# Kernel optimization log

Measured on AMD Instinct MI355X. Metric: run time of the kernel, lower is better.

Reference implementation:

```python
"""Hybrid bidirectional encoder trunk: DEPTH post-norm DeepNorm layers applied to two request batches that share one set of weights.

Each layer:
  x <- LN(alpha * x + W_out @ concat(A(x), B(x), C(x)))
  x <- LN(alpha * x + SwiGLU(x))
A single combined input projection feeds three parallel head groups:
  A: chunked spatial gating (gMLP SGU), 4 channel groups x 64, full 128x128 position mixing inside each 128-token chunk
  B: differential attention, 4 heads (q/k: 2 x 64 per head, v: 128 per head), ALiBi |t-s| penalty on both softmax maps
  C: 2-D neighbourhood attention on a GRID_W-wide token grid, 4 heads x 64, window min(8,ROWS) x 16, learned 2-D relative bias
Inputs:  x_prompt (BATCH, SEQ, D_MODEL), x_sample (DEC_BATCH, DEC_SEQ, D_MODEL), then the weights
Outputs: (y_prompt (BATCH, SEQ, D_MODEL), y_sample (DEC_BATCH, DEC_SEQ, D_MODEL))
"""
import math
import jax
import jax.numpy as jnp
from jax import lax
import numpy as np

D_MODEL = 1024
BATCH = 8
SEQ = 2048
DEPTH = 2
DEC_BATCH = 16
DEC_SEQ = 4096

HEAD_DIM = 64
A_GROUPS = 4
A_WIDTH = A_GROUPS * HEAD_DIM
CHUNK = 128
B_HEADS = 4
B_WIDTH = B_HEADS * 2 * HEAD_DIM
C_HEADS = 4
C_WIDTH = C_HEADS * HEAD_DIM
MIX_WIDTH = A_WIDTH + B_WIDTH + C_WIDTH
IN_WIDTH = 2 * A_WIDTH + 3 * B_WIDTH + 3 * C_WIDTH
GRID_W = 64
NA_ROWS_MAX = 8
NA_COLS = 16
RPB_ROWS = 2 * NA_ROWS_MAX - 1
RPB_COLS = 2 * NA_COLS - 1
D_FF = ((8 * D_MODEL // 3 + 255) // 256) * 256
DEEPNORM_ALPHA = (2 * DEPTH) ** 0.25
DEEPNORM_BETA = (8 * DEPTH) ** -0.25
LN_EPS = 1e-5
Q_BLOCK = 128


def layer_norm(x, g, b):
    xf = x.astype(jnp.float32)
    mu = jnp.mean(xf, axis=-1, keepdims=True)
    xc = xf - mu
    var = jnp.mean(jnp.square(xc), axis=-1, keepdims=True)
    return (xc * lax.rsqrt(var + LN_EPS) * g + b).astype(x.dtype)


def rms_norm(x, g):
    xf = x.astype(jnp.float32)
    ms = jnp.mean(jnp.square(xf), axis=-1, keepdims=True)
    return (xf * lax.rsqrt(ms + LN_EPS) * g).astype(x.dtype)


def split_projection(h):
    sizes = [A_WIDTH, A_WIDTH, B_WIDTH, B_WIDTH, B_WIDTH, C_WIDTH, C_WIDTH, C_WIDTH]
    idx = np.cumsum(sizes)[:-1].tolist()
    return jnp.split(h, idx, axis=-1)


def spatial_gating(u, v, ln_g, ln_b, w_s, b_s):
    bsz, s, _ = u.shape
    v = layer_norm(v, ln_g, ln_b)
    vc = v.reshape(bsz, s // CHUNK, CHUNK, A_GROUPS, HEAD_DIM)
    mixed = jnp.einsum('gts,bnsgc->bntgc', w_s, vc) + jnp.transpose(b_s)[None, None, :, :, None]
    return u * mixed.reshape(bsz, s, A_WIDTH)


def differential_attention(q, k, v, lam, lam_init, subln_g):
    bsz, s = q.shape[0], q.shape[1]
    nb = s // Q_BLOCK
    scale = HEAD_DIM ** -0.5
    slopes = jnp.exp2(-8.0 * jnp.arange(1, B_HEADS + 1, dtype=jnp.float32) / B_HEADS)
    kpos = jnp.arange(s)
    qb = jnp.transpose((q * scale).reshape(bsz, nb, Q_BLOCK, B_HEADS, 2, HEAD_DIM), (1, 0, 2, 3, 4, 5))

    def block(args):
        qi, i = args
        sc = jnp.einsum('bqhcd,bkhcd->bchqk', qi, k, preferred_element_type=jnp.float32)
        qpos = i * Q_BLOCK + jnp.arange(Q_BLOCK)
        dist = jnp.abs(qpos[:, None] - kpos[None, :]).astype(jnp.float32)
        p = jax.nn.softmax(sc - slopes[:, None, None] * dist, axis=-1)
        attn = p[:, 0] - lam * p[:, 1]
        return jnp.einsum('bhqk,bkhe->bqhe', attn.astype(v.dtype), v)

    out = lax.map(block, (qb, jnp.arange(nb)))
    out = jnp.transpose(out, (1, 0, 2, 3, 4)).reshape(bsz, s, B_HEADS, 2 * HEAD_DIM)
    out = rms_norm(out, subln_g) * (1.0 - lam_init)
    return out.reshape(bsz, s, B_WIDTH)


def neighbourhood_attention(q, k, v, rpb):
    bsz, s = q.shape[0], q.shape[1]
    rows = s // GRID_W
    wr = min(NA_ROWS_MAX, rows)
    wc = NA_COLS
    scale = HEAD_DIM ** -0.5
    qg = jnp.transpose((q * scale).reshape(bsz, rows, GRID_W, C_HEADS, HEAD_DIM), (1, 0, 2, 3, 4))
    kg = k.reshape(bsz, rows, GRID_W, C_HEADS, HEAD_DIM)
    vg = v.reshape(bsz, rows, GRID_W, C_HEADS, HEAD_DIM)
    col = jnp.arange(GRID_W)
    col_start = jnp.clip(col - wc // 2, 0, GRID_W - wc)
    key_cols = col_start[:, None] + jnp.arange(wc)[None, :]
    col_off = key_cols - col[:, None] + (NA_COLS - 1)

    def row_block(args):
        qr, r = args
        r_start = jnp.clip(r - wr // 2, 0, rows - wr)
        kr = lax.dynamic_slice_in_dim(kg, r_start, wr, axis=1)
        vr = lax.dynamic_slice_in_dim(vg, r_start, wr, axis=1)
        kn = kr[:, :, key_cols]
        vn = vr[:, :, key_cols]
        row_off = r_start + jnp.arange(wr) - r + (NA_ROWS_MAX - 1)
        bias = rpb[:, row_off[:, None, None], col_off[None, :, :]]
        sc = jnp.einsum('bqhd,biqjhd->bhqij', qr, kn, preferred_element_type=jnp.float32)
        sc = sc + jnp.transpose(bias, (0, 2, 1, 3)).astype(jnp.float32)[None]
        p = jax.nn.softmax(sc.reshape(bsz, C_HEADS, GRID_W, wr * wc), axis=-1)
        p = p.reshape(bsz, C_HEADS, GRID_W, wr, wc)
        return jnp.einsum('bhqij,biqjhd->bqhd', p.astype(vn.dtype), vn)

    out = lax.map(row_block, (qg, jnp.arange(rows)))
    return jnp.transpose(out, (1, 0, 2, 3, 4)).reshape(bsz, s, C_WIDTH)


def token_mix(x, layer, w_in, w_out, a_ln_g, a_ln_b, a_w_s, a_b_s, lq1, lk1, lq2, lk2, subln_g, rpb):
    bsz, s, _ = x.shape
    h = x @ w_in
    a_u, a_v, b_q, b_k, b_v, c_q, c_k, c_v = split_projection(h)
    out_a = spatial_gating(jax.nn.gelu(a_u), jax.nn.gelu(a_v), a_ln_g, a_ln_b, a_w_s, a_b_s)
    lam_init = 0.8 - 0.6 * math.exp(-0.3 * layer)
    lam = (jnp.exp(jnp.sum(lq1.astype(jnp.float32) * lk1.astype(jnp.float32)))
           - jnp.exp(jnp.sum(lq2.astype(jnp.float32) * lk2.astype(jnp.float32))) + lam_init)
    out_b = differential_attention(
        b_q.reshape(bsz, s, B_HEADS, 2, HEAD_DIM),
        b_k.reshape(bsz, s, B_HEADS, 2, HEAD_DIM),
        b_v.reshape(bsz, s, B_HEADS, 2 * HEAD_DIM),
        lam, lam_init, subln_g)
    out_c = neighbourhood_attention(
        c_q.reshape(bsz, s, C_HEADS, HEAD_DIM),
        c_k.reshape(bsz, s, C_HEADS, HEAD_DIM),
        c_v.reshape(bsz, s, C_HEADS, HEAD_DIM), rpb)
    return jnp.concatenate([out_a, out_b, out_c], axis=-1) @ w_out


def swiglu(x, w_gate, w_up, w_down):
    return (jax.nn.silu(x @ w_gate) * (x @ w_up)) @ w_down


def trunk(x, w_in, w_out, a_ln_g, a_ln_b, a_w_s, a_b_s, b_lambda_q1, b_lambda_k1, b_lambda_q2,
          b_lambda_k2, b_subln_g, c_rpb, w_gate, w_up, w_down, ln_g, ln_b):
    for l in range(DEPTH):
        mix = token_mix(x, l, w_in[l], w_out[l], a_ln_g[l], a_ln_b[l], a_w_s[l], a_b_s[l],
                        b_lambda_q1[l], b_lambda_k1[l], b_lambda_q2[l], b_lambda_k2[l],
                        b_subln_g[l], c_rpb[l])
        x = layer_norm(DEEPNORM_ALPHA * x + mix, ln_g[l, 0], ln_b[l, 0])
        x = layer_norm(DEEPNORM_ALPHA * x + swiglu(x, w_gate[l], w_up[l], w_down[l]), ln_g[l, 1], ln_b[l, 1])
    return x


def setup_inputs(seed: int = 0) -> dict:
    key = jax.random.key(seed)
    ks = jax.random.split(key, 20)
    f32 = jnp.float32

    def nrm(k, shape, scale):
        return jax.random.normal(k, shape, f32) * scale

    x_prompt = nrm(ks[0], (BATCH, SEQ, D_MODEL), 1.0)
    x_sample = nrm(ks[1], (DEC_BATCH, DEC_SEQ, D_MODEL), 1.0)
    col_scale = jnp.concatenate([
        jnp.ones((2 * A_WIDTH + 2 * B_WIDTH,), f32),
        jnp.full((B_WIDTH,), DEEPNORM_BETA, f32),
        jnp.ones((2 * C_WIDTH,), f32),
        jnp.full((C_WIDTH,), DEEPNORM_BETA, f32)])
    w_in = nrm(ks[2], (DEPTH, D_MODEL, IN_WIDTH), D_MODEL ** -0.5) * col_scale
    w_out = nrm(ks[3], (DEPTH, MIX_WIDTH, D_MODEL), MIX_WIDTH ** -0.5 * DEEPNORM_BETA)
    a_ln_g = 1.0 + nrm(ks[4], (DEPTH, A_WIDTH), 0.02)
    a_ln_b = nrm(ks[5], (DEPTH, A_WIDTH), 0.02)
    a_w_s = nrm(ks[6], (DEPTH, A_GROUPS, CHUNK, CHUNK), CHUNK ** -0.5)
    a_b_s = 1.0 + nrm(ks[7], (DEPTH, A_GROUPS, CHUNK), 0.02)
    b_lambda_q1 = nrm(ks[8], (DEPTH, HEAD_DIM), 0.1)
    b_lambda_k1 = nrm(ks[9], (DEPTH, HEAD_DIM), 0.1)
    b_lambda_q2 = nrm(ks[10], (DEPTH, HEAD_DIM), 0.1)
    b_lambda_k2 = nrm(ks[11], (DEPTH, HEAD_DIM), 0.1)
    b_subln_g = 1.0 + nrm(ks[12], (DEPTH, 2 * HEAD_DIM), 0.02)
    c_rpb = nrm(ks[13], (DEPTH, C_HEADS, RPB_ROWS, RPB_COLS), 0.02)
    w_gate = nrm(ks[14], (DEPTH, D_MODEL, D_FF), D_MODEL ** -0.5 * DEEPNORM_BETA)
    w_up = nrm(ks[15], (DEPTH, D_MODEL, D_FF), D_MODEL ** -0.5 * DEEPNORM_BETA)
    w_down = nrm(ks[16], (DEPTH, D_FF, D_MODEL), D_FF ** -0.5 * DEEPNORM_BETA)
    ln_g = 1.0 + nrm(ks[17], (DEPTH, 2, D_MODEL), 0.02)
    ln_b = nrm(ks[18], (DEPTH, 2, D_MODEL), 0.02)
    return {'x_prompt': x_prompt, 'x_sample': x_sample, 'w_in': w_in, 'w_out': w_out,
            'a_ln_g': a_ln_g, 'a_ln_b': a_ln_b, 'a_w_s': a_w_s, 'a_b_s': a_b_s,
            'b_lambda_q1': b_lambda_q1, 'b_lambda_k1': b_lambda_k1,
            'b_lambda_q2': b_lambda_q2, 'b_lambda_k2': b_lambda_k2,
            'b_subln_g': b_subln_g, 'c_rpb': c_rpb,
            'w_gate': w_gate, 'w_up': w_up, 'w_down': w_down,
            'ln_g': ln_g, 'ln_b': ln_b}


def reference(x_prompt, x_sample, w_in, w_out, a_ln_g, a_ln_b, a_w_s, a_b_s, b_lambda_q1, b_lambda_k1,
              b_lambda_q2, b_lambda_k2, b_subln_g, c_rpb, w_gate, w_up, w_down, ln_g, ln_b):
    y_prompt = trunk(x_prompt, w_in, w_out, a_ln_g, a_ln_b, a_w_s, a_b_s, b_lambda_q1, b_lambda_k1,
                     b_lambda_q2, b_lambda_k2, b_subln_g, c_rpb, w_gate, w_up, w_down, ln_g, ln_b)
    y_sample = trunk(x_sample, w_in, w_out, a_ln_g, a_ln_b, a_w_s, a_b_s, b_lambda_q1, b_lambda_k1,
                     b_lambda_q2, b_lambda_k2, b_subln_g, c_rpb, w_gate, w_up, w_down, ln_g, ln_b)
    return (y_prompt, y_sample)
```

## Files before the change

### kernel.hip

```cpp
#include <hip/hip_runtime.h>
#include <hip/hip_cooperative_groups.h>
#include <cstdio>
#include <cstdint>
namespace cg = cooperative_groups;

__device__ __forceinline__ int fresh_tid() { int t = threadIdx.x; asm volatile("" : "+v"(t)); return t; }
namespace pg8 {
#define PG8_LAS __attribute__((address_space(3)))
typedef unsigned short bf16_t;
typedef short bf16x8 __attribute__((ext_vector_type(8)));
typedef float f32x4 __attribute__((ext_vector_type(4)));
typedef unsigned u32x4 __attribute__((ext_vector_type(4)));
constexpr int BM = 256, BK = 64, HALF = 128, HTB = HALF * BK * 2  , STAGE_BYTES = 8 * HTB, NXCD = 8, WGM = 8;

__host__ __device__ __forceinline__ int lds_byte(int r, int c) { const int st = (r >> 4) * 2 + (c >> 5), rr = r & 15, cc = c & 31, ob = rr * 64 + cc * 2; return st * 1024 + (ob ^ (((ob >> 9) & 1) << 5)); }
__host__ __device__ __forceinline__ void stage_rc(int b, int& R, int& C) { const int st = b / 1024, sb = b % 1024, swz = sb ^ (((sb >> 9) & 1) << 5); R = (st >> 1) * 16 + swz / 64; C = (st & 1) * 32 + (swz % 64) / 2; }
__host__ __device__ __forceinline__ int perm32(int rho) { const int n = rho >> 4, i = rho & 15; return 8 * (i >> 2) + 4 * n + (i & 3); }

struct Unit { int pm, pn; };
struct Gemm { const bf16_t* A; const bf16_t* Bt; int M, N, K; };

struct StaticOrder {
    int nM, nN, nwg, G, c;
    __host__ __device__ void init(int M, int N, int G_, int c_) { nM = M / BM; nN = N / BM; nwg = nM * nN; G = G_; c = c_; }
// ... 180 lines not shown
struct EpiIn {
    static constexpr bool PERM = true, AFTER_DRAIN = false;
    bf16_t* O;
    __device__ __forceinline__ void operator()(const f32x4 (&acc)[2][2][4][2], const pg8::Unit& u, int wr, int wc, int fr, int fq) const {
        const int row0 = u.pm * 256 + wr * 64 + fr, col0 = u.pn * 256 + wc * 32 + 8 * fq;
        const bool dog = u.pn < 2;
        const float sc = (u.pn == 2 || u.pn == 3 || u.pn == 8) ? QSCALE : 1.0f;
#pragma unroll
        for (int ai = 0; ai < 2; ++ai)
#pragma unroll
            for (int m = 0; m < 4; ++m) {
                bf16_t* rowp = O + (size_t)(row0 + ai * 128 + m * 16) * INW + col0;
#pragma unroll
                for (int bj = 0; bj < 2; ++bj) {
                    f32x4 v0 = acc[ai][bj][m][0], v1 = acc[ai][bj][m][1];
                    if (dog) {
#pragma unroll
                        for (int e = 0; e < 4; ++e) { v0[e] = gelu_tanh(v0[e]); v1[e] = gelu_tanh(v1[e]); }
                    }
                    v0 = v0 * sc; v1 = v1 * sc;
                    u32x4 w; w.x = cvtpk(v0[0], v0[1]); w.y = cvtpk(v0[2], v0[3]); w.z = cvtpk(v1[0], v1[1]); w.w = cvtpk(v1[2], v1[3]);
                    *(u32x4*)(rowp + bj * 128) = w;
                }
            }
    }
};
struct EpiGU {
    static constexpr bool PERM = true, AFTER_DRAIN = false;
    bf16_t* O;
    __device__ __forceinline__ void operator()(const f32x4 (&acc)[2][2][4][2], const pg8::Unit& u, int wr, int wc, int fr, int fq) const {
        const int row0 = u.pm * 256 + wr * 64 + fr, col0 = u.pn * 128 + wc * 32 + 8 * fq;
#pragma unroll
        for (int ai = 0; ai < 2; ++ai)
#pragma unroll
            for (int m = 0; m < 4; ++m) {
                bf16_t* rowp = O + (size_t)(row0 + ai * 128 + m * 16) * FFW + col0;
                f32x4 h0, h1;
#pragma unroll
                for (int e = 0; e < 4; ++e) { h0[e] = silu_f(acc[ai][0][m][0][e]) * acc[ai][1][m][0][e]; h1[e] = silu_f(acc[ai][0][m][1][e]) * acc[ai][1][m][1][e]; }
                u32x4 w; w.x = cvtpk(h0[0], h0[1]); w.y = cvtpk(h0[2], h0[3]); w.z = cvtpk(h1[0], h1[1]); w.w = cvtpk(h1[2], h1[3]);
                *(u32x4*)rowp = w;
            }
    }
};
struct EpiRes {
    static constexpr bool PERM = false, AFTER_DRAIN = false;
    float* X;
    __device__ __forceinline__ void operator()(const f32x4 (&acc)[2][2][4][2], const pg8::Unit& u, int wr, int wc, int fr, int fq) const {
        float* base = X + (size_t)(u.pm * 256 + wr * 64 + fr) * DM + u.pn * 256 + wc * 32 + 4 * fq;
#pragma unroll
        for (int ai = 0; ai < 2; ++ai)
#pragma unroll
            for (int m = 0; m < 4; ++m) {
                float* p = base + (size_t)(ai * 128 + m * 16) * DM;
#pragma unroll
                for (int bj = 0; bj < 2; ++bj)
#pragma unroll
                    for (int n = 0; n < 2; ++n) {
                        const f32x4 s = *(const f32x4*)(p + bj * 128 + n * 16);
                        *(f32x4*)(p + bj * 128 + n * 16) = s * ALPHA + acc[ai][bj][m][n];
                    }
                asm volatile("" ::: "memory");
            }
    }
};

__device__ __forceinline__ void transpose_item(const float* W, int K, int N, bf16_t* WT, int mode, LAS float* scr, int item, int lane) {
    const int nblk = N / 32, kb = item / nblk, nb = item % nblk, k0 = 64 * kb, n0 = 32 * nb;
    const int rowbase = (mode == 0) ? n0 : (256 * (n0 / 128) + (n0 % 128) + (mode == 2 ? 128 : 0));
#pragma unroll 8
    for (int i = 0; i < 32; ++i) { const int kk = 2 * i + (lane >> 5); scr[kk * 33 + (lane & 31)] = W[(size_t)(k0 + kk) * N + n0 + (lane & 31)]; }
    asm volatile("s_waitcnt lgkmcnt(0)" ::: "memory");
    const int c = lane & 7;
#pragma unroll
    for (int j = 0; j < 4; ++j) {
        const int n = (lane >> 3) + 8 * j; const LAS float* s = scr + (8 * c) * 33 + n;
        u32x4 o; o.x = cvtpk(s[0 * 33], s[1 * 33]); o.y = cvtpk(s[2 * 33], s[3 * 33]); o.z = cvtpk(s[4 * 33], s[5 * 33]); o.w = cvtpk(s[6 * 33], s[7 * 33]);
        *(u32x4*)(WT + (size_t)(rowbase + n) * K + k0 + 8 * c) = o;
    }
    asm volatile("s_waitcnt lgkmcnt(0)" ::: "memory");
}

__device__ __forceinline__ void prologue(const Args& a, LAS unsigned char* lds) {
    const int tid = fresh_tid(), lane = tid & 63, wave = tid >> 6;
    const int G = gridDim.x, gw = blockIdx.x * 8 + wave, NGW = G * 8;
    LAS float* scr = (LAS float*)(lds + wave * 16384);
    constexpr int I_IN = 16 * 88, I_OUT = 16 * 32, I_G = 16 * 88, I_D = 44 * 32, I_L = I_IN + I_OUT + 2 * I_G + I_D;
    unsigned char* ws = a.ws;
    for (int it = gw; it < NLAYER * I_L; it += NGW) {
        const int l = it / I_L; int r = it % I_L;
        if (r < I_IN) { transpose_item(a.in[2] + (size_t)l * DM * INW, DM, INW, (bf16_t*)(ws + WS_WIN) + (size_t)l * INW * DM, 0, scr, r, lane); continue; } r -= I_IN;
        if (r < I_OUT) { transpose_item(a.in[3] + (size_t)l * DM * DM, DM, DM, (bf16_t*)(ws + WS_WOUT) + (size_t)l * DM * DM, 0, scr, r, lane); continue; } r -= I_OUT;
        if (r < I_G) { transpose_item(a.in[14] + (size_t)l * DM * FFW, DM, FFW, (bf16_t*)(ws + WS_WGU) + (size_t)l * 2 * FFW * DM, 1, scr, r, lane); continue; } r -= I_G;
        if (r < I_G) { transpose_item(a.in[15] + (size_t)l * DM * FFW, DM, FFW, (bf16_t*)(ws + WS_WGU) + (size_t)l * 2 * FFW * DM, 2, scr, r, lane); continue; } r -= I_G;
        transpose_item(a.in[16] + (size_t)l * FFW * DM, FFW, DM, (bf16_t*)(ws + WS_WD) + (size_t)l * DM * FFW, 0, scr, r, lane);
    }
    const int gt = blockIdx.x * 512 + tid, NGT = G * 512;
    for (int i = gt; i < 131072 / 4; i += NGT) {
        const f32x4 v = *(const f32x4*)(a.in[6] + (size_t)i * 4);
        u32x2 o; o.x = cvtpk(v[0], v[1]); o.y = cvtpk(v[2], v[3]);
        *(u32x2*)((bf16_t*)(ws + WS_WSB) + (size_t)i * 4) = o;
    }
    bf16_t* XB = (bf16_t*)(ws + WS_XB);
    for (int i = gt; i < T_TOK * DM / 8; i += NGT) {
        const size_t e = (size_t)i * 8;
        const float* src = (e < (size_t)T_PROMPT * DM) ? (a.in[0] + e) : (a.in[1] + (e - (size_t)T_PROMPT * DM));
        const f32x4 v0 = *(const f32x4*)src, v1 = *(const f32x4*)(src + 4);
        u32x4 o; o.x = cvtpk(v0[0], v0[1]); o.y = cvtpk(v0[2], v0[3]); o.z = cvtpk(v1[0], v1[1]); o.w = cvtpk(v1[2], v1[3]);
        *(u32x4*)(XB + e) = o;
        *(f32x4*)(a.out + e) = v0; *(f32x4*)(a.out + e + 4) = v1;
    }
}

__device__ __forceinline__ void ln_phase(float* X, bf16_t* XB, const float* g, const float* b, bool write_b) {
    const int tid = fresh_tid(), lane = tid & 63, wave = tid >> 6;
    const int gw = blockIdx.x * 8 + wave, NGW = gridDim.x * 8;
    f32x4 gv[4], bv[4];
#pragma unroll
    for (int j = 0; j < 4; ++j) { gv[j] = *(const f32x4*)(g + 4 * lane + 256 * j); bv[j] = *(const f32x4*)(b + 4 * lane + 256 * j); }
    for (int row = gw; row < T_TOK; row += NGW) {
        float* xr = X + (size_t)row * DM + 4 * lane;
        f32x4 v[4]; float s = 0.f;
#pragma unroll
        for (int j = 0; j < 4; ++j) { v[j] = *(const f32x4*)(xr + 256 * j); s += (v[j][0] + v[j][1]) + (v[j][2] + v[j][3]); }
        const float mean = wave_sum(s) * (1.0f / DM); float s2 = 0.f;
#pragma unroll
        for (int j = 0; j < 4; ++j) { v[j] = v[j] - mean; s2 += (v[j][0] * v[j][0] + v[j][1] * v[j][1]) + (v[j][2] * v[j][2] + v[j][3] * v[j][3]); }
        const float rstd = 1.0f / sqrtf(wave_sum(s2) * (1.0f / DM) + LN_EPS);
#pragma unroll
        for (int j = 0; j < 4; ++j) {
            const f32x4 o = v[j] * rstd * gv[j] + bv[j];
            *(f32x4*)(xr + 256 * j) = o;
            if (write_b) { u32x2 w; w.x = cvtpk(o[0], o[1]); w.y = cvtpk(o[2], o[3]); *(u32x2*)(XB + (size_t)row * DM + 4 * lane + 256 * j) = w; }
        }
    }
}

#define MFMA32(a, b, c) __builtin_amdgcn_mfma_f32_32x32x16_bf16((a), (b), (c), 0, 0, 0)
#define MFMA16(a, b, c) __builtin_amdgcn_mfma_f32_16x16x32_bf16((a), (b), (c), 0, 0, 0)

constexpr int SG_P = 272;
__device__ __forceinline__ void sgu_unit(LAS unsigned char* lds, const bf16_t* H, bf16_t* MIX, int chunk, const float* lng, const float* lnb, const bf16_t* wsb, const float* bs) {
    const int tid = fresh_tid(), lane = tid & 63, wave = tid >> 6;
    const int t0 = chunk * 128;
    __syncthreads();
    {
        const int s = tid >> 2, q = tid & 3;
        const bf16_t* src = H + (size_t)(t0 + s) * INW + 256 + 64 * q;
        u32x4 raw[8]; float sum = 0.f;
#pragma unroll
        for (int i = 0; i < 8; ++i) { raw[i] = *(const u32x4*)(src + 8 * i);
#pragma unroll
            for (int e = 0; e < 4; ++e) sum += bflo(raw[i][e]) + bfhi(raw[i][e]); }
        sum += __shfl_xor(sum, 1); sum += __shfl_xor(sum, 2);
        const float mean = sum * (1.0f / 256.0f); float sq = 0.f;
#pragma unroll
        for (int i = 0; i < 8; ++i)
#pragma unroll
            for (int e = 0; e < 4; ++e) { const float a = bflo(raw[i][e]) - mean, b = bfhi(raw[i][e]) - mean; sq += a * a + b * b; }
        sq += __shfl_xor(sq, 1); sq += __shfl_xor(sq, 2);
        const float rstd = 1.0f / sqrtf(sq * (1.0f / 256.0f) + LN_EPS);
#pragma unroll
        for (int i = 0; i < 8; ++i)
#pragma unroll
            for (int e = 0; e < 4; ++e) {
                const int ch = 64 * q + 8 * i + 2 * e;
                const float a = (bflo(raw[i][e]) - mean) * rstd * lng[ch] + lnb[ch];
                const float b = (bfhi(raw[i][e]) - mean) * rstd * lng[ch + 1] + lnb[ch + 1];
                const unsigned w = cvtpk(a, b);
                *(LAS unsigned short*)(lds + ch * SG_P + s * 2) = (unsigned short)(w & 0xffffu);
                *(LAS unsigned short*)(lds + (ch + 1) * SG_P + s * 2) = (unsigned short)(w >> 16);
            }
    }
    __syncthreads();
    {
        const int g = wave >> 1, th = wave & 1, fr = lane & 15, fq = lane >> 4;
        f32x4 acc[4][4];
#pragma unroll
        for (int ct = 0; ct < 4; ++ct)
#pragma unroll
            for (int tt = 0; tt < 4; ++tt) acc[ct][tt] = (f32x4){0.f, 0.f, 0.f, 0.f};
        const bf16_t* wg = wsb + (size_t)g * 128 * 128;
#pragma unroll
        for (int ks = 0; ks < 4; ++ks) {
            bf16x8 xf[4], yf[4];
#pragma unroll
            for (int ct = 0; ct < 4; ++ct) xf[ct] = *(const LAS bf16x8*)(lds + (g * 64 + 16 * ct + fr) * SG_P + (32 * ks + 8 * fq) * 2);
#pragma unroll
            for (int tt = 0; tt < 4; ++tt) yf[tt] = *(const bf16x8*)(wg + (size_t)(64 * th + 16 * tt + fr) * 128 + 32 * ks + 8 * fq);
#pragma unroll
            for (int ct = 0; ct < 4; ++ct)
#pragma unroll
                for (int tt = 0; tt < 4; ++tt) acc[ct][tt] = MFMA16(xf[ct], yf[tt], acc[ct][tt]);
        }
#pragma unroll
        for (int tt = 0; tt < 4; ++tt) {
            const int t = 64 * th + 16 * tt + fr;
            const float bias = bs[g * 128 + t];
#pragma unroll
            for (int ct = 0; ct < 4; ++ct) {
                const int c = g * 64 + 16 * ct + 4 * fq;
                const u32x2 uu = *(const u32x2*)(H + (size_t)(t0 + t) * INW + c);
                const float o0 = bflo(uu.x) * (acc[ct][tt][0] + bias), o1 = bfhi(uu.x) * (acc[ct][tt][1] + bias);
                const float o2 = bflo(uu.y) * (acc[ct][tt][2] + bias), o3 = bfhi(uu.y) * (acc[ct][tt][3] + bias);
                u32x2 w; w.x = cvtpk(o0, o1); w.y = cvtpk(o2, o3);
                *(u32x2*)(MIX + (size_t)(t0 + t) * DM + c) = w;
            }
        }
    }
}

constexpr int KP = 272, VP = 144, ATT_V_OFF = 64 * KP, ATT_Q_OFF = ATT_V_OFF + 128 * VP;
__device__ __forceinline__ int perm16(int x) { return (x & 3) | ((x & 4) << 1) | ((x & 8) >> 1); }
__device__ __forceinline__ void dattn_unit(LAS unsigned char* lds, const bf16_t* H, bf16_t* MIX, int tok0, int S, int h, int qb, float lam, float slope2,
                                           const float* subg, float outscale) {
    const int tid = fresh_tid(), lane = tid & 63, wave = tid >> 6, l32 = lane & 31, hi = lane >> 5;
    const int q0 = qb * 256 + wave * 32;
    LAS unsigned char* qlds = lds + ATT_Q_OFF + wave * (32 * KP) + l32 * KP + hi * 16;
    {
        const bf16_t* qsrc = H + (size_t)(tok0 + q0) * INW + 512 + h * 128;
#pragma unroll
        for (int i = 0; i < 8; ++i) {
            const int ch = lane + 64 * i, row = ch >> 4, part = ch & 15;
            *(LAS u32x4*)(lds + ATT_Q_OFF + wave * (32 * KP) + row * KP + part * 16) = *(const u32x4*)(qsrc + (size_t)row * INW + part * 8);
        }
    }
    f32x16 O[2][4];
#pragma unroll
    for (int c = 0; c < 2; ++c)
#pragma unroll
        for (int et = 0; et < 4; ++et)
#pragma unroll
            for (int j = 0; j < 16; ++j) O[c][et][j] = 0.f;
    float mrun[2] = {-1e30f, -1e30f}, lrun[2] = {0.f, 0.f};
    const int kkey0 = tid >> 4, kpart = tid & 15;
    const int vkey = lane, vec0 = wave;
    const bf16_t* kg = H + (size_t)(tok0 + kkey0) * INW + 1024 + h * 128 + kpart * 8;
    const bf16_t* vg = H + (size_t)(tok0 + vkey) * INW + 1536 + h * 128 + vec0 * 8;
    const int vpos = (vkey & ~15) | perm16(vkey & 15);
    u32x4 kr0, kr1, vr0, vr1;
    kr0 = *(const u32x4*)kg; kr1 = *(const u32x4*)(kg + (size_t)32 * INW);
    vr0 = *(const u32x4*)vg; vr1 = *(const u32x4*)(vg + 64);
    const int nt = S / 64;
    for (int t = 0; t < nt; ++t) {
        __syncthreads();
        *(LAS u32x4*)(lds + kkey0 * KP + kpart * 16) = kr0;
        *(LAS u32x4*)(lds + (kkey0 + 32) * KP + kpart * 16) = kr1;
#pragma unroll
        for (int i = 0; i < 4; ++i) {
            *(LAS unsigned short*)(lds + ATT_V_OFF + (vec0 * 8 + 2 * i) * VP + vpos * 2) = (unsigned short)(vr0[i] & 0xffffu);
            *(LAS unsigned short*)(lds + ATT_V_OFF + (vec0 * 8 + 2 * i + 1) * VP + vpos * 2) = (unsigned short)(vr0[i] >> 16);
            *(LAS unsigned short*)(lds + ATT_V_OFF + (vec0 * 8 + 64 + 2 * i) * VP + vpos * 2) = (unsigned short)(vr1[i] & 0xffffu);
            *(LAS unsigned short*)(lds + ATT_V_OFF + (vec0 * 8 + 64 + 2 * i + 1) * VP + vpos * 2) = (unsigned short)(vr1[i] >> 16);
        }
        __syncthreads();
        if (t + 1 < nt) {
            const size_t adv = (size_t)(t + 1) * 64 * INW;
            kr0 = *(const u32x4*)(kg + adv); kr1 = *(const u32x4*)(kg + adv + (size_t)32 * INW);
            vr0 = *(const u32x4*)(vg + adv); vr1 = *(const u32x4*)(vg + adv + 64);
        }
        const int k0 = t * 64;
        const float dq = (float)(q0 + l32 - k0 - 4 * hi);
#pragma unroll
        for (int c = 0; c < 2; ++c) {
#pragma unroll
            for (int kt = 0; kt < 2; ++kt) {
                f32x16 sv;
#pragma unroll
                for (int j = 0; j < 16; ++j) sv[j] = -slope2 * fabsf(dq - (float)(32 * kt + (j & 3) + 8 * (j >> 2)));
#pragma unroll
                for (int s = 0; s < 4; ++s) {
                    const bf16x8 kf = *(const LAS bf16x8*)(lds + (32 * kt + l32) * KP + (c * 64 + s * 16 + hi * 8) * 2);
                    const bf16x8 qfr = *(const LAS bf16x8*)(qlds + (c * 64 + s * 16) * 2);
                    sv = MFMA32(kf, qfr, sv);
                }
                __builtin_amdgcn_sched_barrier(0);
                float mx = sv[0];
#pragma unroll
                for (int j = 1; j < 16; ++j) mx = fmaxf(mx, sv[j]);
                mx = swap_max(mx);
                if (__any(mx > mrun[c])) {
                    const float mn = fmaxf(mrun[c], mx);
                    const float alpha = fast_exp2(mrun[c] - mn);
                    mrun[c] = mn; lrun[c] *= alpha;
#pragma unroll
                    for (int et = 0; et < 4; ++et)
#pragma unroll
                        for (int j = 0; j < 16; ++j) O[c][et][j] *= alpha;
                }
                const float mcur = mrun[c];
                float ps = 0.f;
#pragma unroll
                for (int j = 0; j < 16; ++j) { sv[j] = fast_exp2(sv[j] - mcur); ps += sv[j]; }
                lrun[c] += ps;
                bf16x8 pf0, pf1;
                {
                    u32x4 w;
                    w.x = cvtpk(sv[0], sv[1]); w.y = cvtpk(sv[2], sv[3]); w.z = cvtpk(sv[4], sv[5]); w.w = cvtpk(sv[6], sv[7]); pf0 = __builtin_bit_cast(bf16x8, w);
                    w.x = cvtpk(sv[8], sv[9]); w.y = cvtpk(sv[10], sv[11]); w.z = cvtpk(sv[12], sv[13]); w.w = cvtpk(sv[14], sv[15]); pf1 = __builtin_bit_cast(bf16x8, w);
                }
                __builtin_amdgcn_sched_barrier(0);
#pragma unroll
                for (int et = 0; et < 4; ++et) {
                    const bf16x8 vf0 = *(const LAS bf16x8*)(lds + ATT_V_OFF + (32 * et + l32) * VP + (32 * kt + 8 * hi) * 2);
                    const bf16x8 vf1 = *(const LAS bf16x8*)(lds + ATT_V_OFF + (32 * et + l32) * VP + (32 * kt + 16 + 8 * hi) * 2);
                    O[c][et] = MFMA32(vf0, pf0, O[c][et]);
                    O[c][et] = MFMA32(vf1, pf1, O[c][et]);
                }
                __builtin_amdgcn_sched_barrier(0);
            }
        }
    }
    const float r0 = fast_rcp(swap_sum(lrun[0])), r1 = lam * fast_rcp(swap_sum(lrun[1]));
    float ss = 0.f;
#pragma unroll
    for (int et = 0; et < 4; ++et)
#pragma unroll
        for (int j = 0; j < 16; ++j) { const float o = O[0][et][j] * r0 - O[1][et][j] * r1; O[0][et][j] = o; ss += o * o; }
    ss = swap_sum(ss);
    const float rms = outscale / sqrtf(ss * (1.0f / 128.0f) + LN_EPS);
    bf16_t* orow = MIX + (size_t)(tok0 + q0 + l32) * DM + 256 + h * 128;
#pragma unroll
    for (int et = 0; et < 4; ++et)
#pragma unroll
        for (int jq = 0; jq < 4; ++jq) {
            const int e = 32 * et + 8 * jq + 4 * hi;
            const f32x4 gq = *(const f32x4*)(subg + e);
            u32x2 w; w.x = cvtpk(O[0][et][4 * jq] * rms * gq[0], O[0][et][4 * jq + 1] * rms * gq[1]);
            w.y = cvtpk(O[0][et][4 * jq + 2] * rms * gq[2], O[0][et][4 * jq + 3] * rms * gq[3]);
            *(u32x2*)(orow + e) = w;
        }
}

__device__ __forceinline__ void na_unit(const bf16_t* H, bf16_t* MIX, int tok0, int rows, int r, const float* rpb) {
    const int tid = fresh_tid(), lane = tid & 63, wave = tid >> 6, fr = lane & 15, fq = lane >> 4;
    const int h = wave >> 1;
    const int rs = min(max(r - 4, 0), rows - 8);
    for (int cgi = 0; cgi < 2; ++cgi) {
        const int cgp = 2 * (wave & 1) + cgi;
        const int kc0 = (cgp == 0) ? 0 : (cgp == 1) ? 8 : (cgp == 2) ? 24 : 32;
        const int col = 16 * cgp + fr;
        const int qtok = tok0 + r * 64 + col;
        bf16x8 qf[2];
#pragma unroll
        for (int ks = 0; ks < 2; ++ks) qf[ks] = *(const bf16x8*)(H + (size_t)qtok * INW + 2048 + h * 64 + ks * 32 + fq * 8);
        f32x4 sc[8][2];
#pragma unroll
        for (int i = 0; i < 8; ++i)
#pragma unroll
            for (int t = 0; t < 2; ++t) {
                const int ktok = tok0 + (rs + i) * 64 + kc0 + 16 * t + fr;
                const bf16_t* kp = H + (size_t)ktok * INW + 2304 + h * 64 + fq * 8;
                const bf16x8 k0 = *(const bf16x8*)kp, k1 = *(const bf16x8*)(kp + 32);
                f32x4 a = (f32x4){0.f, 0.f, 0.f, 0.f};
                a = MFMA16(k0, qf[0], a); a = MFMA16(k1, qf[1], a);
                sc[i][t] = a;
            }
        const int cs = min(max(col - 8, 0), 48);
        float mx = -1e30f;
#pragma unroll
        for (int i = 0; i < 8; ++i) {
            const int row_off = rs + i - r + 7;
#pragma unroll
            for (int t = 0; t < 2; ++t)
#pragma unroll
                for (int ii = 0; ii < 4; ++ii) {
                    const int kc = kc0 + 16 * t + 4 * fq + ii;
                    const bool valid = (kc >= cs) && (kc < cs + 16);
                    const int col_off = valid ? (kc - col + 15) : 0;
                    const float bias = rpb[(h * 15 + row_off) * 31 + col_off] * LOG2E;
                    const float v = valid ? (sc[i][t][ii] + bias) : -1e30f;
                    sc[i][t][ii] = v; mx = fmaxf(mx, v);
                }
        }
        mx = fmaxf(mx, __shfl_xor(mx, 16)); mx = fmaxf(mx, __shfl_xor(mx, 32));
        float sum = 0.f;
#pragma unroll
        for (int i = 0; i < 8; ++i)
#pragma unroll
            for (int t = 0; t < 2; ++t)
#pragma unroll
                for (int ii = 0; ii < 4; ++ii) { const float p = fast_exp2(sc[i][t][ii] - mx); sc[i][t][ii] = p; sum += p; }
        sum += __shfl_xor(sum, 16); sum += __shfl_xor(sum, 32);
        const float rinv = fast_rcp(sum);
        f32x4 o[4];
#pragma unroll
        for (int et = 0; et < 4; ++et) o[et] = (f32x4){0.f, 0.f, 0.f, 0.f};
#pragma unroll
        for (int i = 0; i < 8; ++i) {
            u32x4 w; w.x = cvtpk(sc[i][0][0], sc[i][0][1]); w.y = cvtpk(sc[i][0][2], sc[i][0][3]); w.z = cvtpk(sc[i][1][0], sc[i][1][1]); w.w = cvtpk(sc[i][1][2], sc[i][1][3]);
            const bf16x8 pf = __builtin_bit_cast(bf16x8, w);
            const bf16_t* vbase = H + (size_t)(tok0 + (rs + i) * 64 + kc0 + 4 * fq) * INW + 2560 + h * 64 + fr;
#pragma unroll
            for (int et = 0; et < 4; ++et) {
                bf16x8 vf;
#pragma unroll
                for (int ii = 0; ii < 4; ++ii) {
                    vf[ii] = (short)vbase[(size_t)ii * INW + 16 * et];
                    vf[4 + ii] = (short)vbase[(size_t)(16 + ii) * INW + 16 * et];
                }
                o[et] = MFMA16(vf, pf, o[et]);
            }
        }
        bf16_t* orow = MIX + (size_t)qtok * DM + 768 + h * 64 + 4 * fq;
#pragma unroll
        for (int et = 0; et < 4; ++et) {
            u32x2 w; w.x = cvtpk(o[et][0] * rinv, o[et][1] * rinv); w.y = cvtpk(o[et][2] * rinv, o[et][3] * rinv);
            *(u32x2*)(orow + 16 * et) = w;
        }
    }
}

__global__ void __launch_bounds__(512, 2) fwd_megakernel(Args a) {
    extern __shared__ __attribute__((aligned(16))) unsigned char lds_raw[];
    LAS unsigned char* lds = (LAS unsigned char*)lds_raw;
    cg::grid_group grid = cg::this_grid();
    const int G = gridDim.x, bx = blockIdx.x;
    unsigned char* ws = a.ws;
    bf16_t* XB = (bf16_t*)(ws + WS_XB); bf16_t* MIX = (bf16_t*)(ws + WS_MIX); bf16_t* Hb = (bf16_t*)(ws + WS_H);
    float* OUT = a.out;

    prologue(a, lds);
    grid.sync();

    for (int l = 0; l < NLAYER; ++l) {
        {
            pg8::Gemm g{XB, (const bf16_t*)(ws + WS_WIN) + (size_t)l * INW * DM, T_TOK, INW, DM};
            pg8::StaticOrder S; S.init(T_TOK, INW, G, bx);
            EpiIn E{Hb};
            pg8::gemm_phase<EpiIn, pg8::StaticOrder, true, true>(lds, g, S, E);
        }
        grid.sync();
        {
            const int lane = threadIdx.x & 63;
            const float lam_init = (l == 0) ? 0.2f : (0.8f - 0.6f * 0.7408182206817179f);
            const float s1 = wave_sum(a.in[8][l * 64 + lane] * a.in[9][l * 64 + lane]);
            const float s2 = wave_sum(a.in[10][l * 64 + lane] * a.in[11][l * 64 + lane]);
            const float lam = expf(s1) - expf(s2) + lam_init;
            const float* subg = a.in[12] + l * 128;
            const int x = bx & 7, m = bx >> 3;
            for (int u = bx; u < 1280; u += G) {
                int tok0, S, h, qb;
                if (u < 1024) { const int j = u >> 8, uu = u & 255, xx = uu & 7, mm = uu >> 3; const int bh = j * 16 + xx * 2 + (mm >> 4); qb = mm & 15; S = S_SAMPLE; tok0 = T_PROMPT + (bh >> 2) * S_SAMPLE; h = bh & 3; }
                else { const int uu = u - 1024, xx = uu & 7, mm = uu >> 3; const int bh = xx * 4 + (mm >> 3); qb = mm & 7; S = S_PROMPT; tok0 = (bh >> 2) * S_PROMPT; h = bh & 3; }
                const float slope2 = LOG2E * exp2f(-2.0f * (float)(h + 1));
                dattn_unit(lds, Hb, MIX, tok0, S, h, qb, lam, slope2, subg, 1.0f - lam_init);
            }
            for (int c = bx; c < T_TOK / 128; c += G)
                sgu_unit(lds, Hb, MIX, c, a.in[4] + l * 256, a.in[5] + l * 256, (const bf16_t*)(ws + WS_WSB) + (size_t)l * 4 * 128 * 128, a.in[7] + l * 512);
            const int nrows = T_TOK / 64;
            for (int k = bx; k < nrows; k += G) {
                int R = k;
                if (G == 256) R = x * 160 + m * 5 + (k >> 8);
                int tok0, rows, r;
                if (R < 256) { tok0 = (R >> 5) * S_PROMPT; rows = 32; r = R & 31; }
                else { const int Rp = R - 256; tok0 = T_PROMPT + (Rp >> 6) * S_SAMPLE; rows = 64; r = Rp & 63; }
                na_unit(Hb, MIX, tok0, rows, r, a.in[13] + l * 4 * 15 * 31);
            }
        }
        grid.sync();
        {
            pg8::Gemm g{MIX, (const bf16_t*)(ws + WS_WOUT) + (size_t)l * DM * DM, T_TOK, DM, DM};
            pg8::StaticOrder S; S.init(T_TOK, DM, G, bx);
            EpiRes E{OUT};
            pg8::gemm_phase<EpiRes, pg8::StaticOrder, true, true>(lds, g, S, E);
        }
        grid.sync();
        ln_phase(OUT, XB, a.in[17] + (l * 2 + 0) * DM, a.in[18] + (l * 2 + 0) * DM, true);
        grid.sync();
        {
            pg8::Gemm g{XB, (const bf16_t*)(ws + WS_WGU) + (size_t)l * 2 * FFW * DM, T_TOK, 2 * FFW, DM};
            pg8::StaticOrder S; S.init(T_TOK, 2 * FFW, G, bx);
            EpiGU E{Hb};
            pg8::gemm_phase<EpiGU, pg8::StaticOrder, true, true>(lds, g, S, E);
        }
        grid.sync();
        {
            pg8::Gemm g{Hb, (const bf16_t*)(ws + WS_WD) + (size_t)l * DM * FFW, T_TOK, DM, FFW};
            pg8::StaticOrder S; S.init(T_TOK, DM, G, bx);
            EpiRes E{OUT};
            pg8::gemm_phase<EpiRes, pg8::StaticOrder, true, true>(lds, g, S, E);
        }
        grid.sync();
        ln_phase(OUT, XB, a.in[17] + (l * 2 + 1) * DM, a.in[18] + (l * 2 + 1) * DM, l + 1 < NLAYER);
        if (l + 1 < NLAYER) grid.sync();
    }
}

extern "C" void kernel_launch(void* const* d_in, const int* in_sizes, int n_in, void* d_out, int out_size, void* d_ws, size_t ws_size, hipStream_t stream) {
    static int grid_blocks = 0;
    if (grid_blocks == 0) {
        if (n_in != 19 || ws_size < WS_END) { fprintf(stderr, "kernel_launch: unexpected n_in %d / ws_size %zu\n", n_in, ws_size); grid_blocks = -1; return; }
        int dev = 0, cus = 0, per_cu = 0;
        hipGetDevice(&dev);
        hipDeviceGetAttribute(&cus, hipDeviceAttributeMultiprocessorCount, dev);
        if (hipFuncSetAttribute((const void*)fwd_megakernel, hipFuncAttributeMaxDynamicSharedMemorySize, LDS_BYTES) != hipSuccess) fprintf(stderr, "kernel_launch: hipFuncSetAttribute failed\n");
        if (hipOccupancyMaxActiveBlocksPerMultiprocessor(&per_cu, (const void*)fwd_megakernel, 512, LDS_BYTES) != hipSuccess || per_cu < 1) { fprintf(stderr, "kernel_launch: occupancy query says %d\n", per_cu); per_cu = 1; }
        (void)hipGetLastError();
        grid_blocks = cus * per_cu;
    }
    if (grid_blocks < 0) return;
    Args a{};
    for (int i = 0; i < 19; ++i) a.in[i] = (const float*)d_in[i];
    a.out = (float*)d_out; a.ws = (unsigned char*)d_ws;
    void* args[] = {&a};
    hipError_t e = hipLaunchCooperativeKernel((const void*)fwd_megakernel, dim3(grid_blocks), dim3(512), args, LDS_BYTES, stream);
    if (e != hipSuccess) fprintf(stderr, "cooperative launch failed: %s (grid %d)\n", hipGetErrorString(e), grid_blocks);
}
```

Before: 8.667 ms.

## Double-buffer K/V in differential attention with diagonal-first tile order and transposed V reads

```diff
diff --git a/kernel.hip b/kernel.hip
--- a/kernel.hip
+++ b/kernel.hip
@@ -286,7 +286,7 @@
 }
 
 __device__ __forceinline__ void prologue(const Args& a, LAS unsigned char* lds) {
-    const int tid = fresh_tid(), lane = tid & 63, wave = tid >> 6;
+    const int tid = fresh_tid(), lane = tid & 63, wave = __builtin_amdgcn_readfirstlane(tid >> 6);
     const int G = gridDim.x, gw = blockIdx.x * 8 + wave, NGW = G * 8;
     LAS float* scr = (LAS float*)(lds + wave * 16384);
     constexpr int I_IN = 16 * 88, I_OUT = 16 * 32, I_G = 16 * 88, I_D = 44 * 32, I_L = I_IN + I_OUT + 2 * I_G + I_D;
@@ -317,7 +317,7 @@
 }
 
 __device__ __forceinline__ void ln_phase(float* X, bf16_t* XB, const float* g, const float* b, bool write_b) {
-    const int tid = fresh_tid(), lane = tid & 63, wave = tid >> 6;
+    const int tid = fresh_tid(), lane = tid & 63, wave = __builtin_amdgcn_readfirstlane(tid >> 6);
     const int gw = blockIdx.x * 8 + wave, NGW = gridDim.x * 8;
     f32x4 gv[4], bv[4];
 #pragma unroll
@@ -345,7 +345,7 @@
 
 constexpr int SG_P = 272;
 __device__ __forceinline__ void sgu_unit(LAS unsigned char* lds, const bf16_t* H, bf16_t* MIX, int chunk, const float* lng, const float* lnb, const bf16_t* wsb, const float* bs) {
-    const int tid = fresh_tid(), lane = tid & 63, wave = tid >> 6;
+    const int tid = fresh_tid(), lane = tid & 63, wave = __builtin_amdgcn_readfirstlane(tid >> 6);
     const int t0 = chunk * 128;
     __syncthreads();
     {
@@ -414,13 +414,83 @@
     }
 }
 
-constexpr int KP = 272, VP = 144, ATT_V_OFF = 64 * KP, ATT_Q_OFF = ATT_V_OFF + 128 * VP;
+constexpr int KP = 272, VP = 272, ATT_KBUF = 64 * KP, ATT_VBUF = 64 * VP, ATT_BUF = ATT_KBUF + ATT_VBUF, ATT_Q_OFF = 2 * ATT_BUF;
+typedef short v4i16_t __attribute__((ext_vector_type(4)));
+__device__ __forceinline__ v4i16_t vtr(const LAS unsigned char* p) { return __builtin_amdgcn_ds_read_tr16_b64_v4i16((LAS v4i16_t*)p); }
+static_assert(ATT_Q_OFF + 8 * 32 * KP <= LDS_BYTES, "attention LDS map");
 __device__ __forceinline__ int perm16(int x) { return (x & 3) | ((x & 4) << 1) | ((x & 8) >> 1); }
+__device__ __forceinline__ void dattn_block(LAS unsigned char* kbuf, LAS unsigned char* vbuf, LAS unsigned char* qlds, int c, int kt, bool first, int kb, int q0, float dq, float slope2,
+                                            f32x16 (&O)[4], float& negm, float& lrun, int l32, int hi) {
+    constexpr float THR = 8.0f, SKIP = -36.0f;
+    f32x16 sv;
+    float dql = dq - (float)(32 * kt); asm volatile("" : "+v"(dql));
+    if (kb + 31 <= q0 || kb >= q0 + 31) {
+        const float sg = (kb + 31 <= q0) ? 1.0f : -1.0f;
+        const float coef = sg * slope2, base = negm - coef * dql;
+#pragma unroll
+        for (int j = 0; j < 16; ++j) sv[j] = fmaf(coef, (float)((j & 3) + 8 * (j >> 2)), base);
+    } else {
+#pragma unroll
+        for (int j = 0; j < 16; ++j) sv[j] = fmaf(-slope2, fabsf(dql - (float)((j & 3) + 8 * (j >> 2))), negm);
+    }
+#pragma unroll
+    for (int s = 0; s < 4; ++s) {
+        const bf16x8 kf = *(const LAS bf16x8*)(kbuf + (32 * kt + l32) * KP + (c * 64 + s * 16 + hi * 8) * 2);
+        const bf16x8 qfr = *(const LAS bf16x8*)(qlds + (c * 64 + s * 16) * 2);
+        sv = MFMA32(kf, qfr, sv);
+        if (s & 1) __builtin_amdgcn_sched_barrier(0);
+    }
+    float mx = fmaxf(fmaxf(sv[0], sv[1]), sv[2]);
+#pragma unroll
+    for (int j = 3; j < 15; j += 2) mx = fmaxf(fmaxf(mx, sv[j]), sv[j + 1]);
+    mx = fmaxf(mx, sv[15]);
+    mx = swap_max(mx);
+    if (first || __any(mx > THR)) {
+        const float delta = (first || mx > THR) ? mx : 0.0f;
+        const float alpha = fast_exp2(-delta);
+        negm -= delta; lrun *= alpha;
+#pragma unroll
+        for (int j = 0; j < 16; ++j) sv[j] -= delta;
+#pragma unroll
+        for (int et = 0; et < 4; ++et)
+#pragma unroll
+            for (int j = 0; j < 16; ++j) asm volatile("v_mul_f32 %0, %0, %1" : "+v"(O[et][j]) : "v"(alpha));
+    }
+    float ps = 0.f;
+#pragma unroll
+    for (int j = 0; j < 16; ++j) { sv[j] = fast_exp2(sv[j]); ps += sv[j]; }
+    lrun += ps;
+    bf16x8 pf0, pf1;
+    {
+        u32x4 w;
+        w.x = cvtpk(sv[0], sv[1]); w.y = cvtpk(sv[2], sv[3]); w.z = cvtpk(sv[4], sv[5]); w.w = cvtpk(sv[6], sv[7]); pf0 = __builtin_bit_cast(bf16x8, w);
+        w.x = cvtpk(sv[8], sv[9]); w.y = cvtpk(sv[10], sv[11]); w.z = cvtpk(sv[12], sv[13]); w.w = cvtpk(sv[14], sv[15]); pf1 = __builtin_bit_cast(bf16x8, w);
+    }
+#pragma unroll
+    for (int et = 0; et < 4; ++et) {
+        const v4i16_t a0 = vtr(vbuf + (32 * kt) * VP + 64 * et), a1 = vtr(vbuf + (32 * kt + 8) * VP + 64 * et);
+        const v4i16_t b0 = vtr(vbuf + (32 * kt + 16) * VP + 64 * et), b1 = vtr(vbuf + (32 * kt + 24) * VP + 64 * et);
+        const bf16x8 vf0 = (bf16x8){a0[0], a0[1], a0[2], a0[3], a1[0], a1[1], a1[2], a1[3]};
+        const bf16x8 vf1 = (bf16x8){b0[0], b0[1], b0[2], b0[3], b1[0], b1[1], b1[2], b1[3]};
+        O[et] = MFMA32(vf0, pf0, O[et]);
+        O[et] = MFMA32(vf1, pf1, O[et]);
+    }
+}
+__device__ __forceinline__ void dattn_write_k(LAS unsigned char* kbuf, int kkey0, int kpart, const u32x4& r0, const u32x4& r1) {
+    *(LAS u32x4*)(kbuf + kkey0 * KP + kpart * 16) = r0;
+    *(LAS u32x4*)(kbuf + (kkey0 + 32) * KP + kpart * 16) = r1;
+}
 __device__ __forceinline__ void dattn_unit(LAS unsigned char* lds, const bf16_t* H, bf16_t* MIX, int tok0, int S, int h, int qb, float lam, float slope2,
                                            const float* subg, float outscale) {
-    const int tid = fresh_tid(), lane = tid & 63, wave = tid >> 6, l32 = lane & 31, hi = lane >> 5;
+    const int tid = fresh_tid(), lane = tid & 63, wave = __builtin_amdgcn_readfirstlane(tid >> 6), l32 = lane & 31, hi = lane >> 5;
     const int q0 = qb * 256 + wave * 32;
     LAS unsigned char* qlds = lds + ATT_Q_OFF + wave * (32 * KP) + l32 * KP + hi * 16;
+    const int kkey0 = tid >> 4, kpart = tid & 15;
+    const bf16_t* kg = H + (size_t)(tok0 + kkey0) * INW + 1024 + h * 128 + kpart * 8;
+    const bf16_t* vg = kg + 512;
+    const int vtr_off = (4 * hi + ((lane & 15) >> 2)) * VP + 32 * ((lane >> 4) & 1) + 8 * (lane & 3);
+    const int nt = S / 64;
+    __syncthreads();
     {
         const bf16_t* qsrc = H + (size_t)(tok0 + q0) * INW + 512 + h * 128;
 #pragma unroll
@@ -429,98 +499,58 @@
             *(LAS u32x4*)(lds + ATT_Q_OFF + wave * (32 * KP) + row * KP + part * 16) = *(const u32x4*)(qsrc + (size_t)row * INW + part * 8);
         }
     }
-    f32x16 O[2][4];
-#pragma unroll
-    for (int c = 0; c < 2; ++c)
-#pragma unroll
-        for (int et = 0; et < 4; ++et)
-#pragma unroll
-            for (int j = 0; j < 16; ++j) O[c][et][j] = 0.f;
-    float mrun[2] = {-1e30f, -1e30f}, lrun[2] = {0.f, 0.f};
-    const int kkey0 = tid >> 4, kpart = tid & 15;
-    const int vkey = lane, vec0 = wave;
-    const bf16_t* kg = H + (size_t)(tok0 + kkey0) * INW + 1024 + h * 128 + kpart * 8;
-    const bf16_t* vg = H + (size_t)(tok0 + vkey) * INW + 1536 + h * 128 + vec0 * 8;
-    const int vpos = (vkey & ~15) | perm16(vkey & 15);
-    u32x4 kr0, kr1, vr0, vr1;
-    kr0 = *(const u32x4*)kg; kr1 = *(const u32x4*)(kg + (size_t)32 * INW);
-    vr0 = *(const u32x4*)vg; vr1 = *(const u32x4*)(vg + 64);
-    const int nt = S / 64;
-    for (int t = 0; t < nt; ++t) {
+    int lo = 4 * qb - 1, hiT = 4 * qb + 4; bool tog = false;
+    int tcur = 4 * qb;
+    {
+        const size_t adv = (size_t)tcur * 64 * INW;
+        const u32x4 a0 = *(const u32x4*)(kg + adv), a1 = *(const u32x4*)(kg + adv + (size_t)32 * INW);
+        const u32x4 b0 = *(const u32x4*)(vg + adv), b1 = *(const u32x4*)(vg + adv + (size_t)32 * INW);
+        dattn_write_k(lds, kkey0, kpart, a0, a1);
+        dattn_write_k(lds + ATT_KBUF, kkey0, kpart, b0, b1);
+    }
+    f32x16 O0[4], O1[4];
+#pragma unroll
+    for (int et = 0; et < 4; ++et)
+#pragma unroll
+        for (int j = 0; j < 16; ++j) { O0[et][j] = 0.f; O1[et][j] = 0.f; }
+    float negm0 = 0.f, negm1 = 0.f, lrun0 = 0.f, lrun1 = 0.f;
+#pragma clang loop unroll(disable)
+    for (int step = 0; step < nt; ++step) {
+        LAS unsigned char* kb_ = lds + (step & 1) * ATT_BUF;
+        LAS unsigned char* vb_ = kb_ + ATT_KBUF;
+        LAS unsigned char* kn_ = lds + ((step & 1) ^ 1) * ATT_BUF;
+        LAS unsigned char* vn_ = kn_ + ATT_KBUF;
         __syncthreads();
-        *(LAS u32x4*)(lds + kkey0 * KP + kpart * 16) = kr0;
-        *(LAS u32x4*)(lds + (kkey0 + 32) * KP + kpart * 16) = kr1;
-#pragma unroll
-        for (int i = 0; i < 4; ++i) {
-            *(LAS unsigned short*)(lds + ATT_V_OFF + (vec0 * 8 + 2 * i) * VP + vpos * 2) = (unsigned short)(vr0[i] & 0xffffu);
-            *(LAS unsigned short*)(lds + ATT_V_OFF + (vec0 * 8 + 2 * i + 1) * VP + vpos * 2) = (unsigned short)(vr0[i] >> 16);
-            *(LAS unsigned short*)(lds + ATT_V_OFF + (vec0 * 8 + 64 + 2 * i) * VP + vpos * 2) = (unsigned short)(vr1[i] & 0xffffu);
-            *(LAS unsigned short*)(lds + ATT_V_OFF + (vec0 * 8 + 64 + 2 * i + 1) * VP + vpos * 2) = (unsigned short)(vr1[i] >> 16);
-        }
-        __syncthreads();
-        if (t + 1 < nt) {
-            const size_t adv = (size_t)(t + 1) * 64 * INW;
-            kr0 = *(const u32x4*)(kg + adv); kr1 = *(const u32x4*)(kg + adv + (size_t)32 * INW);
-            vr0 = *(const u32x4*)(vg + adv); vr1 = *(const u32x4*)(vg + adv + 64);
-        }
-        const int k0 = t * 64;
+        const int k0 = tcur * 64;
+        const bool more = step + 1 < nt;
+        size_t adv = 0;
+        if (more) {
+            int tn;
+            if (step + 1 < 4) tn = 4 * qb + step + 1;
+            else { const bool takeLo = (lo >= 0) && (hiT >= nt || tog); tog = !tog; if (takeLo) { tn = lo; --lo; } else { tn = hiT; ++hiT; } }
+            tcur = tn;
+            adv = (size_t)tn * 64 * INW;
+        }
+        u32x4 r0, r1;
+        if (more) { r0 = *(const u32x4*)(kg + adv); r1 = *(const u32x4*)(kg + adv + (size_t)32 * INW); }
         const float dq = (float)(q0 + l32 - k0 - 4 * hi);
-#pragma unroll
-        for (int c = 0; c < 2; ++c) {
-#pragma unroll
-            for (int kt = 0; kt < 2; ++kt) {
-                f32x16 sv;
-#pragma unroll
-                for (int j = 0; j < 16; ++j) sv[j] = -slope2 * fabsf(dq - (float)(32 * kt + (j & 3) + 8 * (j >> 2)));
-#pragma unroll
-                for (int s = 0; s < 4; ++s) {
-                    const bf16x8 kf = *(const LAS bf16x8*)(lds + (32 * kt + l32) * KP + (c * 64 + s * 16 + hi * 8) * 2);
-                    const bf16x8 qfr = *(const LAS bf16x8*)(qlds + (c * 64 + s * 16) * 2);
-                    sv = MFMA32(kf, qfr, sv);
-                }
-                __builtin_amdgcn_sched_barrier(0);
-                float mx = sv[0];
-#pragma unroll
-                for (int j = 1; j < 16; ++j) mx = fmaxf(mx, sv[j]);
-                mx = swap_max(mx);
-                if (__any(mx > mrun[c])) {
-                    const float mn = fmaxf(mrun[c], mx);
-                    const float alpha = fast_exp2(mrun[c] - mn);
-                    mrun[c] = mn; lrun[c] *= alpha;
-#pragma unroll
-                    for (int et = 0; et < 4; ++et)
-#pragma unroll
-                        for (int j = 0; j < 16; ++j) O[c][et][j] *= alpha;
-                }
-                const float mcur = mrun[c];
-                float ps = 0.f;
-#pragma unroll
-                for (int j = 0; j < 16; ++j) { sv[j] = fast_exp2(sv[j] - mcur); ps += sv[j]; }
-                lrun[c] += ps;
-                bf16x8 pf0, pf1;
-                {
-                    u32x4 w;
-                    w.x = cvtpk(sv[0], sv[1]); w.y = cvtpk(sv[2], sv[3]); w.z = cvtpk(sv[4], sv[5]); w.w = cvtpk(sv[6], sv[7]); pf0 = __builtin_bit_cast(bf16x8, w);
-                    w.x = cvtpk(sv[8], sv[9]); w.y = cvtpk(sv[10], sv[11]); w.z = cvtpk(sv[12], sv[13]); w.w = cvtpk(sv[14], sv[15]); pf1 = __builtin_bit_cast(bf16x8, w);
-                }
-                __builtin_amdgcn_sched_barrier(0);
-#pragma unroll
-                for (int et = 0; et < 4; ++et) {
-                    const bf16x8 vf0 = *(const LAS bf16x8*)(lds + ATT_V_OFF + (32 * et + l32) * VP + (32 * kt + 8 * hi) * 2);
-                    const bf16x8 vf1 = *(const LAS bf16x8*)(lds + ATT_V_OFF + (32 * et + l32) * VP + (32 * kt + 16 + 8 * hi) * 2);
-                    O[c][et] = MFMA32(vf0, pf0, O[c][et]);
-                    O[c][et] = MFMA32(vf1, pf1, O[c][et]);
-                }
-                __builtin_amdgcn_sched_barrier(0);
-            }
-        }
-    }
-    const float r0 = fast_rcp(swap_sum(lrun[0])), r1 = lam * fast_rcp(swap_sum(lrun[1]));
+        dattn_block(kb_, vb_ + vtr_off, qlds, 0, 0, step == 0, k0, q0, dq, slope2, O0, negm0, lrun0, l32, hi);
+        __builtin_amdgcn_sched_barrier(0);
+        if (more) { dattn_write_k(kn_, kkey0, kpart, r0, r1); r0 = *(const u32x4*)(vg + adv); r1 = *(const u32x4*)(vg + adv + (size_t)32 * INW); }
+        dattn_block(kb_, vb_ + vtr_off, qlds, 0, 1, false, k0 + 32, q0, dq, slope2, O0, negm0, lrun0, l32, hi);
+        __builtin_amdgcn_sched_barrier(0);
+        dattn_block(kb_, vb_ + vtr_off, qlds, 1, 0, step == 0, k0, q0, dq, slope2, O1, negm1, lrun1, l32, hi);
+        __builtin_amdgcn_sched_barrier(0);
+        if (more) dattn_write_k(vn_, kkey0, kpart, r0, r1);
+        dattn_block(kb_, vb_ + vtr_off, qlds, 1, 1, false, k0 + 32, q0, dq, slope2, O1, negm1, lrun1, l32, hi);
+        __builtin_amdgcn_sched_barrier(0);
+    }
+    const float r0 = fast_rcp(swap_sum(lrun0)), r1 = lam * fast_rcp(swap_sum(lrun1));
     float ss = 0.f;
 #pragma unroll
     for (int et = 0; et < 4; ++et)
 #pragma unroll
-        for (int j = 0; j < 16; ++j) { const float o = O[0][et][j] * r0 - O[1][et][j] * r1; O[0][et][j] = o; ss += o * o; }
+        for (int j = 0; j < 16; ++j) { const float o = O0[et][j] * r0 - O1[et][j] * r1; O0[et][j] = o; ss += o * o; }
     ss = swap_sum(ss);
     const float rms = outscale / sqrtf(ss * (1.0f / 128.0f) + LN_EPS);
     bf16_t* orow = MIX + (size_t)(tok0 + q0 + l32) * DM + 256 + h * 128;
@@ -530,14 +560,14 @@
         for (int jq = 0; jq < 4; ++jq) {
             const int e = 32 * et + 8 * jq + 4 * hi;
             const f32x4 gq = *(const f32x4*)(subg + e);
-            u32x2 w; w.x = cvtpk(O[0][et][4 * jq] * rms * gq[0], O[0][et][4 * jq + 1] * rms * gq[1]);
-            w.y = cvtpk(O[0][et][4 * jq + 2] * rms * gq[2], O[0][et][4 * jq + 3] * rms * gq[3]);
+            u32x2 w; w.x = cvtpk(O0[et][4 * jq] * rms * gq[0], O0[et][4 * jq + 1] * rms * gq[1]);
+            w.y = cvtpk(O0[et][4 * jq + 2] * rms * gq[2], O0[et][4 * jq + 3] * rms * gq[3]);
             *(u32x2*)(orow + e) = w;
         }
 }
 
 __device__ __forceinline__ void na_unit(const bf16_t* H, bf16_t* MIX, int tok0, int rows, int r, const float* rpb) {
-    const int tid = fresh_tid(), lane = tid & 63, wave = tid >> 6, fr = lane & 15, fq = lane >> 4;
+    const int tid = fresh_tid(), lane = tid & 63, wave = __builtin_amdgcn_readfirstlane(tid >> 6), fr = lane & 15, fq = lane >> 4;
     const int h = wave >> 1;
     const int rs = min(max(r - 4, 0), rows - 8);
     for (int cgi = 0; cgi < 2; ++cgi) {
@@ -636,18 +666,18 @@
         }
         grid.sync();
         {
-            const int lane = threadIdx.x & 63;
+            const int lane = fresh_tid() & 63;
             const float lam_init = (l == 0) ? 0.2f : (0.8f - 0.6f * 0.7408182206817179f);
             const float s1 = wave_sum(a.in[8][l * 64 + lane] * a.in[9][l * 64 + lane]);
             const float s2 = wave_sum(a.in[10][l * 64 + lane] * a.in[11][l * 64 + lane]);
-            const float lam = expf(s1) - expf(s2) + lam_init;
+            const float lam = __uint_as_float(__builtin_amdgcn_readfirstlane(__float_as_uint(expf(s1) - expf(s2) + lam_init)));
             const float* subg = a.in[12] + l * 128;
             const int x = bx & 7, m = bx >> 3;
             for (int u = bx; u < 1280; u += G) {
                 int tok0, S, h, qb;
                 if (u < 1024) { const int j = u >> 8, uu = u & 255, xx = uu & 7, mm = uu >> 3; const int bh = j * 16 + xx * 2 + (mm >> 4); qb = mm & 15; S = S_SAMPLE; tok0 = T_PROMPT + (bh >> 2) * S_SAMPLE; h = bh & 3; }
                 else { const int uu = u - 1024, xx = uu & 7, mm = uu >> 3; const int bh = xx * 4 + (mm >> 3); qb = mm & 7; S = S_PROMPT; tok0 = (bh >> 2) * S_PROMPT; h = bh & 3; }
-                const float slope2 = LOG2E * exp2f(-2.0f * (float)(h + 1));
+                const float slope2 = LOG2E * ((h == 0) ? 0.25f : (h == 1) ? 0.0625f : (h == 2) ? 0.015625f : 0.00390625f);
                 dattn_unit(lds, Hb, MIX, tok0, S, h, qb, lam, slope2, subg, 1.0f - lam_init);
             }
             for (int c = bx; c < T_TOK / 128; c += G)
```

Result: faster. 8.176 ms (-5.7%).
